# Optimization experiments

Hardware: AMD Instinct MI355X
Metric: run time of the kernel (lower is better)

## Reference

```python
import jax, jax.numpy as jnp
from jax import lax
import numpy as np

D_MODEL = 1024
BATCH = 2
SEQ = 16384
DEPTH = 2
DEC_BATCH = 4
DEC_SEQ = 4096

GRID_W = 64
N_MEM = 256
EPS = 1e-6
CONV_W = 1024
CONV_K = 3
NA_HEADS = 16
NA_HEAD_DIM = 64
NA_W = NA_HEADS * NA_HEAD_DIM
NA_WIN_ROWS = 8
NA_WIN_COLS = 16
LRU_W = 1024
LRU_BLOCKS = 8
LRU_BW = LRU_W // LRU_BLOCKS
LRU_CONV_K = 4
LRU_C = 8.0
SGU_W = 1024
SGU_GROUPS = 8
SGU_GD = SGU_W // SGU_GROUPS
SGU_CHUNK = 128
MEM_HEADS = 4
MEM_HEAD_DIM = 128
MEM_W = MEM_HEADS * MEM_HEAD_DIM
N_EVEN = (DEPTH + 1) // 2
N_ODD = DEPTH // 2
EVEN_SIZES = (CONV_W, CONV_W, CONV_W, CONV_W, NA_W, NA_W, NA_W, NA_W, MEM_W, MEM_W)
ODD_SIZES = (LRU_W, LRU_W, SGU_W, SGU_W, SGU_W, MEM_W, MEM_W)
EVEN_IN = sum(EVEN_SIZES)
ODD_IN = sum(ODD_SIZES)
EVEN_OUT = CONV_W + NA_W + MEM_W
ODD_OUT = LRU_W + SGU_W + MEM_W


def rmsnorm(x, g):
    xf = x.astype(jnp.float32)
    y = xf * lax.rsqrt(jnp.mean(xf * xf, axis=-1, keepdims=True) + EPS)
    return (y * g.astype(jnp.float32)).astype(x.dtype)


def split_cols(z, sizes):
    idx = [int(s) for s in np.cumsum(sizes)[:-1]]
    return jnp.split(z, idx, axis=-1)


def depthwise_conv(x, w, b, pad_left):
    K = w.shape[0]
    T = x.shape[1]
    xp = jnp.pad(x, ((0, 0), (pad_left, K - 1 - pad_left), (0, 0)))
    y = b
    for j in range(K):
        y = y + w[j] * xp[:, j:j + T]
    return y


def neighbourhood_attention(q, k, v, rpb):
    Bsz, T, H, Dh = q.shape
    rows = T // GRID_W
    wr = min(NA_WIN_ROWS, rows)
    qg = q.reshape(Bsz, rows, GRID_W, H, Dh) * (Dh ** -0.5)
    kg = k.reshape(Bsz, rows, GRID_W, H, Dh)
    vg = v.reshape(Bsz, rows, GRID_W, H, Dh)
    col = jnp.arange(GRID_W)
    cstart = jnp.clip(col - NA_WIN_COLS // 2, 0, GRID_W - NA_WIN_COLS)
    col_ok = (col[None, :] >= cstart[:, None]) & (col[None, :] < cstart[:, None] + NA_WIN_COLS)
    dc_idx = jnp.clip(col[None, :] - col[:, None], -(NA_WIN_COLS - 1), NA_WIN_COLS - 1) + NA_WIN_COLS - 1
    rpb32 = rpb.astype(jnp.float32)

    def row_block(r):
        rstart = jnp.clip(r - wr // 2, 0, rows - wr)
        k_blk = lax.dynamic_slice_in_dim(kg, rstart, wr, axis=1)
        v_blk = lax.dynamic_slice_in_dim(vg, rstart, wr, axis=1)
        q_r = lax.dynamic_index_in_dim(qg, r, axis=1, keepdims=False)
        s = jnp.einsum('bchd,bwkhd->bhcwk', q_r, k_blk).astype(jnp.float32)
        dr_idx = rstart + jnp.arange(wr) - r + NA_WIN_ROWS - 1
        bias = rpb32[:, dr_idx[None, :, None], dc_idx[:, None, :]]
        s = jnp.where(col_ok[None, None, :, None, :], s + bias[None], -jnp.inf)
        p = jax.nn.softmax(s, axis=(-2, -1)).astype(v.dtype)
        return jnp.einsum('bhcwk,bwkhd->bchd', p, v_blk)

    out = lax.map(row_block, jnp.arange(rows))
    return jnp.moveaxis(out, 0, 1).reshape(Bsz, T, H * Dh)


def memory_attention(q, mem_k, mem_v):
    Bsz, T = q.shape[:2]
    s = jnp.einsum('bthd,bmhd->bhtm', q, mem_k).astype(jnp.float32) * (MEM_HEAD_DIM ** -0.5)
    p = jax.nn.softmax(s, axis=-1).astype(q.dtype)
    return jnp.einsum('bhtm,bmhd->bthd', p, mem_v).reshape(Bsz, T, MEM_W)


def lru_combine(c1, c2):
    a1, b1 = c1
    a2, b2 = c2
    return a1 * a2, a2 * b1 + b2


def rglru_direction(xc, wa, ba, wi, bi, lam, reverse):
    Bsz, T, _ = xc.shape
    xb = xc.reshape(Bsz, T, LRU_BLOCKS, LRU_BW)
    r = jax.nn.sigmoid(jnp.einsum('btni,nij->btnj', xb, wa.astype(jnp.float32)).reshape(Bsz, T, LRU_W) + ba.astype(jnp.float32))
    i = jax.nn.sigmoid(jnp.einsum('btni,nij->btnj', xb, wi.astype(jnp.float32)).reshape(Bsz, T, LRU_W) + bi.astype(jnp.float32))
    log_a = -LRU_C * r * jax.nn.softplus(-lam.astype(jnp.float32))
    a = jnp.exp(log_a)
    b = jnp.sqrt(-jnp.expm1(2.0 * log_a)) * (i * xc)
    _, h = lax.associative_scan(lru_combine, (a, b), axis=1, reverse=reverse)
    return h


def spatial_gating(u, v, g, ws, bs):
    Bsz, T, _ = v.shape
    vn = rmsnorm(v, g).reshape(Bsz, T // SGU_CHUNK, SGU_CHUNK, SGU_GROUPS, SGU_GD)
    mixed = jnp.einsum('gpq,bnqgd->bnpgd', ws, vn) + bs.T[None, None, :, :, None]
    return u * mixed.reshape(Bsz, T, SGU_W)


def even_mixer(h, mem_k, mem_v, w_in, conv_w, conv_b, rpb, w_out):
    Bsz, T, _ = h.shape
    bg, cg, xv, ga, q, k, v, gb, qm, gm = split_cols(h @ w_in, EVEN_SIZES)
    ya = bg * depthwise_conv(cg * xv, conv_w, conv_b, CONV_K // 2) * jax.nn.silu(ga)
    hs = (Bsz, T, NA_HEADS, NA_HEAD_DIM)
    yb = neighbourhood_attention(q.reshape(hs), k.reshape(hs), v.reshape(hs), rpb) * jax.nn.silu(gb)
    ym = memory_attention(qm.reshape(Bsz, T, MEM_HEADS, MEM_HEAD_DIM), mem_k, mem_v) * jax.nn.silu(gm)
    return jnp.concatenate([ya, yb, ym], axis=-1) @ w_out


def odd_mixer(h, mem_k, mem_v, w_in, conv_w, conv_b, lru_wa, lru_ba, lru_wi, lru_bi, lru_lam,
              sgu_g, sgu_w, sgu_b, w_out):
    Bsz, T, _ = h.shape
    xr, gc, u, v, gd, qm, gm = split_cols(h @ w_in, ODD_SIZES)
    xc = depthwise_conv(xr, conv_w, conv_b, LRU_CONV_K // 2).astype(jnp.float32)
    hc = (rglru_direction(xc, lru_wa[0], lru_ba[0], lru_wi[0], lru_bi[0], lru_lam[0], False)
          + rglru_direction(xc, lru_wa[1], lru_ba[1], lru_wi[1], lru_bi[1], lru_lam[1], True))
    yc = hc.astype(h.dtype) * jax.nn.silu(gc)
    yd = spatial_gating(u, v, sgu_g, sgu_w, sgu_b) * jax.nn.silu(gd)
    ym = memory_attention(qm.reshape(Bsz, T, MEM_HEADS, MEM_HEAD_DIM), mem_k, mem_v) * jax.nn.silu(gm)
    return jnp.concatenate([yc, yd, ym], axis=-1) @ w_out


def trunk(x, mem, norm_g, mem_norm_g, w_mem_kv, ev_w_in, ev_conv_w, ev_conv_b, ev_rpb, ev_w_out,
          od_w_in, od_conv_w, od_conv_b, od_lru_wa, od_lru_ba, od_lru_wi, od_lru_bi, od_lru_lam,
          od_sgu_g, od_sgu_w, od_sgu_b, od_w_out, final_g):
    Bsz, n_mem, _ = mem.shape
    for layer in range(DEPTH):
        mk, mv = split_cols(rmsnorm(mem, mem_norm_g[layer]) @ w_mem_kv[layer], (MEM_W, MEM_W))
        mk = mk.reshape(Bsz, n_mem, MEM_HEADS, MEM_HEAD_DIM)
        mv = mv.reshape(Bsz, n_mem, MEM_HEADS, MEM_HEAD_DIM)
        h = rmsnorm(x, norm_g[layer])
        if layer % 2 == 0:
            e = layer // 2
            x = x + even_mixer(h, mk, mv, ev_w_in[e], ev_conv_w[e], ev_conv_b[e], ev_rpb[e], ev_w_out[e])
        else:
            o = layer // 2
            x = x + odd_mixer(h, mk, mv, od_w_in[o], od_conv_w[o], od_conv_b[o], od_lru_wa[o], od_lru_ba[o],
                              od_lru_wi[o], od_lru_bi[o], od_lru_lam[o], od_sgu_g[o], od_sgu_w[o], od_sgu_b[o],
                              od_w_out[o])
    return rmsnorm(x, final_g)


def setup_inputs(seed: int = 0) -> dict:
    key = jax.random.key(seed)
    ks = jax.random.split(key, 32)
    f32 = jnp.float32

    def nrm(k, shape, scale):
        return jax.random.normal(k, shape, f32) * scale

    a0 = jax.random.uniform(ks[20], (N_ODD, 2, LRU_W), f32, minval=0.9, maxval=0.999)
    return {
        "x_prompt": nrm(ks[0], (BATCH, SEQ, D_MODEL), 1.0),
        "x_sample": nrm(ks[1], (DEC_BATCH, DEC_SEQ, D_MODEL), 1.0),
        "mem_prompt": nrm(ks[2], (BATCH, N_MEM, D_MODEL), 1.0),
        "mem_sample": nrm(ks[3], (DEC_BATCH, N_MEM, D_MODEL), 1.0),
        "norm_g": 1.0 + nrm(ks[4], (DEPTH, D_MODEL), 0.01),
        "mem_norm_g": 1.0 + nrm(ks[5], (DEPTH, D_MODEL), 0.01),
        "w_mem_kv": nrm(ks[6], (DEPTH, D_MODEL, 2 * MEM_W), D_MODEL ** -0.5),
        "ev_w_in": nrm(ks[7], (N_EVEN, D_MODEL, EVEN_IN), D_MODEL ** -0.5),
        "ev_conv_w": nrm(ks[8], (N_EVEN, CONV_K, CONV_W), CONV_K ** -0.5),
        "ev_conv_b": nrm(ks[9], (N_EVEN, CONV_W), 0.01),
        "ev_rpb": nrm(ks[10], (N_EVEN, NA_HEADS, 2 * NA_WIN_ROWS - 1, 2 * NA_WIN_COLS - 1), 0.1),
        "ev_w_out": nrm(ks[11], (N_EVEN, EVEN_OUT, D_MODEL), EVEN_OUT ** -0.5),
        "od_w_in": nrm(ks[12], (N_ODD, D_MODEL, ODD_IN), D_MODEL ** -0.5),
        "od_conv_w": nrm(ks[13], (N_ODD, LRU_CONV_K, LRU_W), LRU_CONV_K ** -0.5),
        "od_conv_b": nrm(ks[14], (N_ODD, LRU_W), 0.01),
        "od_lru_wa": nrm(ks[15], (N_ODD, 2, LRU_BLOCKS, LRU_BW, LRU_BW), LRU_BW ** -0.5),
        "od_lru_ba": nrm(ks[16], (N_ODD, 2, LRU_W), 0.1),
        "od_lru_wi": nrm(ks[17], (N_ODD, 2, LRU_BLOCKS, LRU_BW, LRU_BW), LRU_BW ** -0.5),
        "od_lru_bi": nrm(ks[18], (N_ODD, 2, LRU_W), 0.1),
        "od_lru_lam": jnp.log(a0) - jnp.log1p(-a0),
        "od_sgu_g": 1.0 + nrm(ks[21], (N_ODD, SGU_W), 0.01),
        "od_sgu_w": nrm(ks[22], (N_ODD, SGU_GROUPS, SGU_CHUNK, SGU_CHUNK), SGU_CHUNK ** -0.5),
        "od_sgu_b": 1.0 + nrm(ks[23], (N_ODD, SGU_GROUPS, SGU_CHUNK), 0.01),
        "od_w_out": nrm(ks[24], (N_ODD, ODD_OUT, D_MODEL), ODD_OUT ** -0.5),
        "final_g": 1.0 + nrm(ks[25], (D_MODEL,), 0.01),
    }


def reference(x_prompt, x_sample, mem_prompt, mem_sample, norm_g, mem_norm_g, w_mem_kv, ev_w_in, ev_conv_w,
              ev_conv_b, ev_rpb, ev_w_out, od_w_in, od_conv_w, od_conv_b, od_lru_wa, od_lru_ba, od_lru_wi,
              od_lru_bi, od_lru_lam, od_sgu_g, od_sgu_w, od_sgu_b, od_w_out, final_g):
    y_prompt = trunk(x_prompt, mem_prompt, norm_g, mem_norm_g, w_mem_kv, ev_w_in, ev_conv_w, ev_conv_b, ev_rpb,
                     ev_w_out, od_w_in, od_conv_w, od_conv_b, od_lru_wa, od_lru_ba, od_lru_wi, od_lru_bi,
                     od_lru_lam, od_sgu_g, od_sgu_w, od_sgu_b, od_w_out, final_g)
    y_sample = trunk(x_sample, mem_sample, norm_g, mem_norm_g, w_mem_kv, ev_w_in, ev_conv_w, ev_conv_b, ev_rpb,
                     ev_w_out, od_w_in, od_conv_w, od_conv_b, od_lru_wa, od_lru_ba, od_lru_wi, od_lru_bi,
                     od_lru_lam, od_sgu_g, od_sgu_w, od_sgu_b, od_w_out, final_g)
    return (y_prompt, y_sample)
```

## Files before the change

kernel.hip:

```cpp
#include <hip/hip_runtime.h>
#include <hip/hip_cooperative_groups.h>
#include <cstdio>
namespace cg = cooperative_groups;
namespace pg8 {
#define PG8_LAS __attribute__((address_space(3)))
typedef unsigned short bf16_t;
typedef short bf16x8 __attribute__((ext_vector_type(8)));
typedef float f32x4 __attribute__((ext_vector_type(4)));
typedef unsigned u32x4 __attribute__((ext_vector_type(4)));
constexpr int BM = 256, BK = 64, HALF = 128, HTB = HALF * BK * 2  , STAGE_BYTES = 8 * HTB, NXCD = 8, WGM = 8;

__host__ __device__ __forceinline__ int lds_byte(int r, int c) { const int st = (r >> 4) * 2 + (c >> 5), rr = r & 15, cc = c & 31, ob = rr * 64 + cc * 2; return st * 1024 + (ob ^ (((ob >> 9) & 1) << 5)); }
__host__ __device__ __forceinline__ void stage_rc(int b, int& R, int& C) { const int st = b / 1024, sb = b % 1024, swz = sb ^ (((sb >> 9) & 1) << 5); R = (st >> 1) * 16 + swz / 64; C = (st & 1) * 32 + (swz % 64) / 2; }
__host__ __device__ __forceinline__ int perm32(int rho) { const int n = rho >> 4, i = rho & 15; return 8 * (i >> 2) + 4 * n + (i & 3); }

struct Unit { int pm, pn; };
struct Gemm { const bf16_t* A; const bf16_t* Bt; int M, N, K; };

struct StaticOrder {
    int nM, nN, nwg, G, c;
    __host__ __device__ void init(int M, int N, int G_, int c_) { nM = M / BM; nN = N / BM; nwg = nM * nN; G = G_; c = c_; }
    __host__ __device__ bool next(int i, Unit& u) const {
        const long L = (long)i * G + c; if (L >= nwg) return false;
        int wgid = (int)L; { const int q = nwg / NXCD, r = nwg % NXCD, xcd = wgid % NXCD, off = wgid / NXCD; wgid = (xcd < r ? xcd * (q + 1) : r * (q + 1) + (xcd - r) * q) + off; }
// ... 179 lines not shown
__device__ __forceinline__ unsigned xb_xcc_id() { return (unsigned)__builtin_amdgcn_s_getreg((3 << 11) | 20) & 0xFu; }
#define XB_SPIN(cond, bar) do { unsigned _sp = 0; while (cond) { __builtin_amdgcn_s_sleep(1); \
    if ((++_sp & 255u) == 0u) { if (xb_ld(&(bar)[XB_TMO])) break; if (_sp > XB_SPIN_CAP) { atomicAdd(&(bar)[XB_TMO], 1u); break; } } } } while (0)

struct XcdBarrier {
    unsigned* bar; unsigned x;
    volatile LAS unsigned* st;
};

__device__ __forceinline__ XcdBarrier xcd_barrier_post(unsigned* bar, volatile LAS unsigned* st) {
    XcdBarrier b; b.bar = bar; b.x = xb_xcc_id(); b.st = st;
    if (threadIdx.x == 0) (void)xb_add(&bar[XB_XCNT(b.x)], 1u);
    return b;
}
__device__ __forceinline__ void xcd_barrier_complete(unsigned* bar, unsigned x, unsigned& nloc, unsigned& nx) {
    const unsigned G = gridDim.x * gridDim.y * gridDim.z;
    unsigned sum, cnt, mine, sp = 0u;
    for (;;) {
        sum = 0u; cnt = 0u; mine = 0u;
#pragma unroll
        for (unsigned j = 0; j < 16; ++j) { const unsigned c = xb_ld(&bar[XB_XCNT(j)]); sum += c; cnt += (c > 0u) ? 1u : 0u; mine = (j == x) ? c : mine; }
        if (sum == G) break;
        __builtin_amdgcn_s_sleep(1);
        if ((++sp & 255u) == 0u) { if (xb_ld(&bar[XB_TMO])) break; if (sp > XB_SPIN_CAP) { atomicAdd(&bar[XB_TMO], 1u); break; } }
    }
    nloc = mine > 0u ? mine : 1u; nx = cnt > 0u ? cnt : 1u;
}

__device__ __forceinline__ void xcd_barrier(const XcdBarrier& b) {
    asm volatile("s_waitcnt vmcnt(0)" ::: "memory");
    __syncthreads();
    if (threadIdx.x == 0) {
        unsigned* bar = b.bar;
        __builtin_amdgcn_s_waitcnt(0);
        unsigned nloc = b.st[0], nx = b.st[1];
        if (nloc == 0u) { xcd_barrier_complete(bar, b.x, nloc, nx); b.st[0] = nloc; b.st[1] = nx; }
        const unsigned old = xb_add(&bar[XB_XSUB(b.x)], 1u);
        const unsigned gen = old / nloc;
        if (old + 1u == (gen + 1u) * nloc) {
            __builtin_amdgcn_fence(__ATOMIC_RELEASE, "agent");
            asm volatile("s_waitcnt vmcnt(0)" ::: "memory");
            const unsigned og = xb_add(&bar[XB_TOP], 1u);
            const unsigned tg = og / nx;
            if (og + 1u == (tg + 1u) * nx) xb_add(&bar[XB_TOPGEN], 1u);
            else XB_SPIN(xb_ld(&bar[XB_TOPGEN]) == tg, bar);
            __builtin_amdgcn_fence(__ATOMIC_ACQUIRE, "agent");
            xb_add(&bar[XB_XGEN(b.x)], 1u);
            asm volatile("s_waitcnt vmcnt(0)" ::: "memory");
        } else {
            XB_SPIN(xb_ld(&bar[XB_XGEN(b.x)]) == gen, bar);
            __builtin_amdgcn_fence(__ATOMIC_ACQUIRE, "agent");
            asm volatile("s_waitcnt vmcnt(0)" ::: "memory");
        }
    }
    __syncthreads();
}

using pg8::bf16_t; using pg8::bf16x8; using pg8::f32x4;
typedef unsigned u32x2_t __attribute__((ext_vector_type(2)));
typedef unsigned u32x4_t __attribute__((ext_vector_type(4)));

constexpr int DM = 1024, SEG = 16384, LDZ = 8192, LDY = 2560;
constexpr float EPS = 1e-6f;
constexpr int LDS_BYTES = 131072 + 64;
constexpr size_t WS_WIN_E = 0;
constexpr size_t WS_WIN_O = WS_WIN_E + (size_t)9216 * 1024 * 2;
constexpr size_t WS_WOUT_E = WS_WIN_O + (size_t)6144 * 1024 * 2;
constexpr size_t WS_WOUT_O = WS_WOUT_E + (size_t)1024 * 2560 * 2;
constexpr size_t WS_WKV = WS_WOUT_O + (size_t)1024 * 2560 * 2;
constexpr size_t WS_LRUW = WS_WKV + (size_t)2 * 1024 * 1024 * 2;
constexpr size_t WS_SGUW = WS_LRUW + (size_t)2 * 2 * 8 * 128 * 128 * 2;
constexpr size_t WS_MEMN = WS_SGUW + (size_t)8 * 128 * 128 * 2;
constexpr size_t WS_MK = WS_MEMN + (size_t)2 * 1536 * 1024 * 2;
constexpr size_t WS_MVT = WS_MK + (size_t)2 * 1536 * 512 * 2;
constexpr size_t WS_H = WS_MVT + (size_t)2 * 512 * 1536 * 2;
constexpr size_t WS_Z = WS_H + (size_t)SEG * 1024 * 2;
constexpr size_t WS_VT = WS_Z + (size_t)SEG * LDZ * 2;
constexpr size_t WS_Y = WS_VT + (size_t)1024 * SEG * 2;
constexpr size_t WS_AGG = WS_Y + (size_t)SEG * LDY * 2;
constexpr size_t WS_CARRY = WS_AGG + (size_t)2 * 128 * 1024 * 2 * 4;
constexpr size_t WS_RSTD = WS_CARRY + (size_t)2 * 128 * 1024 * 4;
constexpr size_t WS_PART = WS_RSTD + (size_t)SEG * 4;
constexpr size_t WS_BAR = WS_PART + (size_t)8 * SEG * 4;
constexpr size_t WS_END = WS_BAR + 16384;

struct Params { const float* in[25]; float* out; unsigned char* ws; };

__device__ __forceinline__ float bf2f(unsigned short b) { return __uint_as_float(((unsigned)b) << 16); }
__device__ __forceinline__ unsigned short f2bf(float f) { unsigned u = __float_as_uint(f); u += 0x7FFFu + ((u >> 16) & 1u); return (unsigned short)(u >> 16); }
__device__ __forceinline__ float bflo(unsigned w) { return __uint_as_float(w << 16); }
__device__ __forceinline__ float bfhi(unsigned w) { return __uint_as_float(w & 0xffff0000u); }
__device__ __forceinline__ unsigned pk2(float lo, float hi) { return pg8::cvt_pk_bf16(lo, hi); }
__device__ __forceinline__ float frcp(float x) { return __builtin_amdgcn_rcpf(x); }
__device__ __forceinline__ float silu(float x) { return x * frcp(1.0f + __expf(-x)); }
__device__ __forceinline__ float sigm(float x) { return frcp(1.0f + __expf(-x)); }
__device__ __forceinline__ float wave_sum(float v) {
#pragma unroll
    for (int o = 1; o < 64; o <<= 1) v += __shfl_xor(v, o);
    return v;
}
__device__ __forceinline__ f32x4 mfma16(bf16x8 a, bf16x8 b, f32x4 c) { return __builtin_amdgcn_mfma_f32_16x16x32_bf16(a, b, c, 0, 0, 0); }
__device__ __forceinline__ bf16x8 ld8(const bf16_t* p) { return *(const bf16x8*)p; }
__device__ __forceinline__ bf16x8 pack8(const float (&v)[8]) {
    u32x4_t w; w.x = pk2(v[0], v[1]); w.y = pk2(v[2], v[3]); w.z = pk2(v[4], v[5]); w.w = pk2(v[6], v[7]);
    return __builtin_bit_cast(bf16x8, w);
}

__device__ __forceinline__ void transpose_tile(const float* src, int R, int C, bf16_t* dst, int tile, float* lds) {
    const int ntc = C >> 6, tr = tile / ntc, tc = tile - tr * ntc, r0 = tr * 64, c0 = tc * 64;
    const int tx = threadIdx.x & 63, ty = threadIdx.x >> 6;
#pragma unroll
    for (int i = 0; i < 8; ++i) { const int r = ty + 8 * i; lds[r * 65 + tx] = src[(size_t)(r0 + r) * C + c0 + tx]; }
    __syncthreads();
#pragma unroll
    for (int i = 0; i < 8; ++i) { const int c = ty + 8 * i; dst[(size_t)(c0 + c) * R + r0 + tx] = f2bf(lds[tx * 65 + c]); }
    __syncthreads();
}

__device__ __forceinline__ void rms_row_bf16(const float* xrow, const float* g, bf16_t* orow, int lane) {
    const f32x4* xr = (const f32x4*)xrow + lane; f32x4 v[4]; float s = 0.f;
#pragma unroll
    for (int j = 0; j < 4; ++j) { v[j] = xr[64 * j]; s += (v[j].x * v[j].x + v[j].y * v[j].y) + (v[j].z * v[j].z + v[j].w * v[j].w); }
    const float rstd = __builtin_amdgcn_rsqf(wave_sum(s) * (1.0f / 1024.0f) + EPS);
    const f32x4* gr = (const f32x4*)g + lane; u32x2_t* o8 = (u32x2_t*)orow + lane;
#pragma unroll
    for (int j = 0; j < 4; ++j) { const f32x4 gg = gr[64 * j]; u32x2_t o; o.x = pk2(v[j].x * rstd * gg.x, v[j].y * rstd * gg.y); o.y = pk2(v[j].z * rstd * gg.z, v[j].w * rstd * gg.w); o8[64 * j] = o; }
}
__device__ __forceinline__ void rms_row_f32(float* xrow, const float* g, int lane) {
    f32x4* xr = (f32x4*)xrow + lane; f32x4 v[4]; float s = 0.f;
#pragma unroll
    for (int j = 0; j < 4; ++j) { v[j] = xr[64 * j]; s += (v[j].x * v[j].x + v[j].y * v[j].y) + (v[j].z * v[j].z + v[j].w * v[j].w); }
    const float rstd = __builtin_amdgcn_rsqf(wave_sum(s) * (1.0f / 1024.0f) + EPS);
    const f32x4* gr = (const f32x4*)g + lane;
#pragma unroll
    for (int j = 0; j < 4; ++j) { const f32x4 gg = gr[64 * j]; f32x4 o; o.x = v[j].x * rstd * gg.x; o.y = v[j].y * rstd * gg.y; o.z = v[j].z * rstd * gg.z; o.w = v[j].w * rstd * gg.w; xr[64 * j] = o; }
}

__device__ __forceinline__ void conv_even_item(const bf16_t* z, const float* cw, const float* cb, bf16_t* y, int t, int T, int lane) {
    const int s = t & (T - 1);
#pragma unroll
    for (int half = 0; half < 2; ++half) {
        const int c0 = half * 512 + lane * 8;
        const bf16_t* zr = z + (size_t)t * LDZ + c0;
        const u32x4_t bg = *(const u32x4_t*)(zr), ga = *(const u32x4_t*)(zr + 3072);
        const u32x4_t cg1 = *(const u32x4_t*)(zr + 1024), xv1 = *(const u32x4_t*)(zr + 2048);
        u32x4_t cg0 = {0, 0, 0, 0}, xv0 = {0, 0, 0, 0}, cg2 = {0, 0, 0, 0}, xv2 = {0, 0, 0, 0};
        if (s > 0) { cg0 = *(const u32x4_t*)(zr - LDZ + 1024); xv0 = *(const u32x4_t*)(zr - LDZ + 2048); }
        if (s < T - 1) { cg2 = *(const u32x4_t*)(zr + LDZ + 1024); xv2 = *(const u32x4_t*)(zr + LDZ + 2048); }
        float w0[8], w1[8], w2[8], bb[8];
#pragma unroll
        for (int e = 0; e < 8; e += 4) {
            const f32x4 a = *(const f32x4*)(cw + c0 + e), b = *(const f32x4*)(cw + 1024 + c0 + e), c = *(const f32x4*)(cw + 2048 + c0 + e), d = *(const f32x4*)(cb + c0 + e);
#pragma unroll
            for (int k = 0; k < 4; ++k) { w0[e + k] = a[k]; w1[e + k] = b[k]; w2[e + k] = c[k]; bb[e + k] = d[k]; }
        }
        float o[8];
#pragma unroll
        for (int k = 0; k < 4; ++k) {
            const float p0l = bflo(cg0[k]) * bflo(xv0[k]), p0h = bfhi(cg0[k]) * bfhi(xv0[k]);
            const float p1l = bflo(cg1[k]) * bflo(xv1[k]), p1h = bfhi(cg1[k]) * bfhi(xv1[k]);
            const float p2l = bflo(cg2[k]) * bflo(xv2[k]), p2h = bfhi(cg2[k]) * bfhi(xv2[k]);
            const float cl = bb[2 * k] + w0[2 * k] * p0l + w1[2 * k] * p1l + w2[2 * k] * p2l;
            const float ch = bb[2 * k + 1] + w0[2 * k + 1] * p0h + w1[2 * k + 1] * p1h + w2[2 * k + 1] * p2h;
            o[2 * k] = bflo(bg[k]) * cl * silu(bflo(ga[k]));
            o[2 * k + 1] = bfhi(bg[k]) * ch * silu(bfhi(ga[k]));
        }
        u32x4_t w; w.x = pk2(o[0], o[1]); w.y = pk2(o[2], o[3]); w.z = pk2(o[4], o[5]); w.w = pk2(o[6], o[7]);
// ... 127 lines not shown
    for (int gi = 0; gi < 2; ++gi) {
        const int tok = tokr + (wid + 8 * gi) * 16 + fr;
        const bf16_t* qp = z + (size_t)tok * LDZ + qcol + h * 128 + fq * 8;
        bf16x8 q[4];
#pragma unroll
        for (int ks = 0; ks < 4; ++ks) q[ks] = ld8(qp + ks * 32);
        u32x2_t gr[8];
#pragma unroll
        for (int dt = 0; dt < 8; ++dt) gr[dt] = *(const u32x2_t*)(z + (size_t)tok * LDZ + gcol + h * 128 + dt * 16 + fq * 4);
        float s[8][8];
        float mx = -1e30f;
#pragma unroll
        for (int kb = 0; kb < 8; ++kb) {
            f32x4 a0 = {0.f, 0.f, 0.f, 0.f}, a1 = {0.f, 0.f, 0.f, 0.f};
#pragma unroll
            for (int ks = 0; ks < 4; ++ks) {
                const LAS unsigned char* kp = kbase + kb * 8192 + ((ks ^ hi) << 6);
                a0 = mfma16(*(const LAS bf16x8*)kp, q[ks], a0); a1 = mfma16(*(const LAS bf16x8*)(kp + 1024), q[ks], a1);
            }
#pragma unroll
            for (int e = 0; e < 8; ++e) { s[kb][e] = (e < 4 ? a0[e & 3] : a1[e & 3]) * 0.08838834764831845f; mx = fmaxf(mx, s[kb][e]); }
        }
        mx = fmaxf(mx, __shfl_xor(mx, 16)); mx = fmaxf(mx, __shfl_xor(mx, 32));
        float sum = 0.f;
#pragma unroll
        for (int kb = 0; kb < 8; ++kb)
#pragma unroll
            for (int e = 0; e < 8; ++e) { const float p = __expf(s[kb][e] - mx); s[kb][e] = p; sum += p; }
        sum += __shfl_xor(sum, 16); sum += __shfl_xor(sum, 32);
        f32x4 o[8];
#pragma unroll
        for (int dt = 0; dt < 8; ++dt) o[dt] = (f32x4){0.f, 0.f, 0.f, 0.f};
#pragma unroll
        for (int kb = 0; kb < 8; ++kb) {
            const bf16x8 pf = pack8(s[kb]);
            const LAS unsigned char* vp = vbase + (((kb ^ hi) & 7) << 6);
#pragma unroll
            for (int dt = 0; dt < 8; ++dt) o[dt] = mfma16(*(const LAS bf16x8*)(vp + dt * 8192), pf, o[dt]);
        }
        const float inv = frcp(sum);
#pragma unroll
        for (int dt = 0; dt < 8; ++dt) {
            const int d4 = dt * 16 + fq * 4;
            u32x2_t ow;
            ow.x = pk2(o[dt][0] * inv * silu(bflo(gr[dt].x)), o[dt][1] * inv * silu(bfhi(gr[dt].x)));
            ow.y = pk2(o[dt][2] * inv * silu(bflo(gr[dt].y)), o[dt][3] * inv * silu(bfhi(gr[dt].y)));
            *(u32x2_t*)(y + (size_t)tok * LDY + 2048 + h * 128 + d4) = ow;
        }
    }
}

template <int CTRL> __device__ __forceinline__ float dppf(float oldv, float src) {
    return __int_as_float(__builtin_amdgcn_update_dpp(__float_as_int(oldv), __float_as_int(src), CTRL, 0xf, 0xf, false));
}
template <int DIR> __device__ __forceinline__ void scan16(float& A, float& B) {
    constexpr int BASE = DIR == 0 ? 0x110 : 0x100;
    { const float ap = dppf<BASE + 1>(1.f, A), bp = dppf<BASE + 1>(0.f, B); B = A * bp + B; A = A * ap; }
    { const float ap = dppf<BASE + 2>(1.f, A), bp = dppf<BASE + 2>(0.f, B); B = A * bp + B; A = A * ap; }
    { const float ap = dppf<BASE + 4>(1.f, A), bp = dppf<BASE + 4>(0.f, B); B = A * bp + B; A = A * ap; }
    { const float ap = dppf<BASE + 8>(1.f, A), bp = dppf<BASE + 8>(0.f, B); B = A * bp + B; A = A * ap; }
}
struct LruW { bf16x8 Wa[4], Wi[4]; float ba[4], bi[4], c8[4]; };
struct LruX { bf16x8 x[2][4]; u32x2_t xr[2]; };
__device__ __forceinline__ void lru_loadw(LruW& W, const bf16_t* lruw, const float* ba_, const float* bi_, const float* lam_, int dir, int blk, int w, int ch4, int lane) {
    const int fr = lane & 15, fq = lane >> 4;
    const bf16_t* wa = lruw + ((size_t)((0 * 2 + dir) * 8 + blk) * 128 + w * 16 + fr) * 128 + fq * 8;
    const bf16_t* wi = lruw + ((size_t)((1 * 2 + dir) * 8 + blk) * 128 + w * 16 + fr) * 128 + fq * 8;
#pragma unroll
    for (int ks = 0; ks < 4; ++ks) { W.Wa[ks] = ld8(wa + ks * 32); W.Wi[ks] = ld8(wi + ks * 32); }
    const f32x4 a = *(const f32x4*)(ba_ + dir * 1024 + ch4), b = *(const f32x4*)(bi_ + dir * 1024 + ch4), l = *(const f32x4*)(lam_ + dir * 1024 + ch4);
#pragma unroll
    for (int jj = 0; jj < 4; ++jj) { W.ba[jj] = a[jj]; W.bi[jj] = b[jj]; W.c8[jj] = -8.0f * log1pf(__expf(-l[jj])); }
}
__device__ __forceinline__ void lru_loadx(LruX& X, const bf16_t* xc, int tok0, int blk, int ch4, int lane) {
    const int fr = lane & 15, fq = lane >> 4;
#pragma unroll
    for (int t = 0; t < 2; ++t) {
        const bf16_t* xp = xc + (size_t)(tok0 + t * 16 + fr) * 1024;
#pragma unroll
        for (int ks = 0; ks < 4; ++ks) X.x[t][ks] = ld8(xp + blk * 128 + fq * 8 + ks * 32);
        X.xr[t] = *(const u32x2_t*)(xp + ch4);
    }
}
template <int DIR, bool FINAL> __device__ __forceinline__ void lru_tile(const bf16x8 (&Xf)[4], const u32x2_t xr, const LruW& W, int lane, float (&hin)[4], float (&arun)[4], float (&hout)[4]) {
    f32x4 accR = {0.f, 0.f, 0.f, 0.f}, accI = {0.f, 0.f, 0.f, 0.f};
#pragma unroll
    for (int ks = 0; ks < 4; ++ks) { accR = mfma16(W.Wa[ks], Xf[ks], accR); accI = mfma16(W.Wi[ks], Xf[ks], accI); }
    const float xv[4] = {bflo(xr.x), bfhi(xr.x), bflo(xr.y), bfhi(xr.y)};
    const int src = (lane & 48) + (DIR == 0 ? 15 : 0);
#pragma unroll
    for (int jj = 0; jj < 4; ++jj) {
        const float rg = sigm(accR[jj] + W.ba[jj]), ig = sigm(accI[jj] + W.bi[jj]);
        float A = __expf(W.c8[jj] * rg);
        float B = __builtin_amdgcn_sqrtf(fmaxf(1.0f - A * A, 0.f)) * (ig * xv[jj]);
        scan16<DIR>(A, B);
        const float hval = A * hin[jj] + B;
        hout[jj] = hval;
        hin[jj] = __shfl(hval, src);
        if (!FINAL) arun[jj] *= __shfl(A, src);
    }
}
template <bool FINAL> __device__ __forceinline__ void lru_item(const bf16_t* xc, const bf16_t* z, const bf16_t* lruw, const float* ba_, const float* bi_, const float* lam_,
                                                               float* agg, const float* carry, bf16_t* y, int item, int lane) {
    const int cgi = item & 63, chunk = item >> 6, blk = cgi >> 3, w = cgi & 7;
    const int fr = lane & 15, fq = lane >> 4;
    const int ch4 = blk * 128 + w * 16 + fq * 4;
    const int tokc = chunk * 128;
    LruX X[2]; LruW W0;
    lru_loadw(W0, lruw, ba_, bi_, lam_, 0, blk, w, ch4, lane);
    lru_loadx(X[0], xc, tokc, blk, ch4, lane);
    unsigned hf[8][2];
    float hin[4], arun[4];
#pragma unroll
    for (int jj = 0; jj < 4; ++jj) { hin[jj] = FINAL ? carry[(size_t)(0 * 128 + chunk) * 1024 + ch4 + jj] : 0.f; arun[jj] = 1.f; }
#pragma unroll
    for (int bi = 0; bi < 8; ++bi) {
        __builtin_amdgcn_sched_barrier(0);
        const int slot = bi < 4 ? (bi & 1) : ((bi + 1) & 1);
        const int pair = bi < 4 ? bi : 7 - bi;
        if (bi + 1 < 8 && bi + 1 != 4) {
            const int nslot = (bi + 1) < 4 ? ((bi + 1) & 1) : ((bi + 2) & 1);
            const int npair = (bi + 1) < 4 ? (bi + 1) : 7 - (bi + 1);
            lru_loadx(X[nslot], xc, tokc + npair * 32, blk, ch4, lane);
        }
        if (bi == 4) {
            lru_loadw(W0, lruw, ba_, bi_, lam_, 1, blk, w, ch4, lane);
            if (!FINAL && fr == 0) {
#pragma unroll
                for (int jj = 0; jj < 4; ++jj) { float2 v; v.x = arun[jj]; v.y = hin[jj]; *(float2*)(agg + ((size_t)(0 * 128 + chunk) * 1024 + ch4 + jj) * 2) = v; }
            }
#pragma unroll
            for (int jj = 0; jj < 4; ++jj) { hin[jj] = FINAL ? carry[(size_t)(1 * 128 + chunk) * 1024 + ch4 + jj] : 0.f; arun[jj] = 1.f; }
        }
#pragma unroll
        for (int k = 0; k < 2; ++k) {
            const int t = bi < 4 ? k : 1 - k;
            const int tt = 2 * pair + t;
            float hv[4];
            if (bi < 4) lru_tile<0, FINAL>(X[slot].x[t], X[slot].xr[t], W0, lane, hin, arun, hv);
            else lru_tile<1, FINAL>(X[slot].x[t], X[slot].xr[t], W0, lane, hin, arun, hv);
            if (FINAL) {
                if (bi < 4) {
                    hf[tt][0] = pk2(hv[0], hv[1]); hf[tt][1] = pk2(hv[2], hv[3]);
                } else {
                    const int tok = tokc + tt * 16 + fr;
                    const u32x2_t gr = *(const u32x2_t*)(z + (size_t)tok * LDZ + 1024 + ch4);
                    const float gc[4] = {bflo(gr.x), bfhi(gr.x), bflo(gr.y), bfhi(gr.y)};
                    const float hfv[4] = {bflo(hf[tt][0]), bfhi(hf[tt][0]), bflo(hf[tt][1]), bfhi(hf[tt][1])};
                    float o[4];
#pragma unroll
                    for (int jj = 0; jj < 4; ++jj) o[jj] = (hfv[jj] + hv[jj]) * silu(gc[jj]);
                    u32x2_t ow; ow.x = pk2(o[0], o[1]); ow.y = pk2(o[2], o[3]);
                    *(u32x2_t*)(y + (size_t)tok * LDY + ch4) = ow;
                }
            }
        }
    }
    if (!FINAL && fr == 0) {
#pragma unroll
        for (int jj = 0; jj < 4; ++jj) { float2 v; v.x = arun[jj]; v.y = hin[jj]; *(float2*)(agg + ((size_t)(1 * 128 + chunk) * 1024 + ch4 + jj) * 2) = v; }
    }
}
__device__ __forceinline__ void carry_phase(const float* agg, float* carry, int nseq, int gtid, int gthreads) {
    const int nc = 128 / nseq;
    for (int idx = gtid; idx < 2 * nseq * 1024; idx += gthreads) {
        const int ch = idx & 1023, rest = idx >> 10, dir = rest & 1, sq = rest >> 1, base = sq * nc;
        float h = 0.f;
#pragma unroll 8
        for (int c = 0; c < nc; ++c) {
            const int C = base + (dir == 0 ? c : nc - 1 - c);
            const size_t o = (size_t)(dir * 128 + C) * 1024 + ch;
            const float2 ah = *(const float2*)(agg + o * 2);
            carry[o] = h;
            h = ah.x * h + ah.y;
        }
    }
}

__device__ __forceinline__ void sgu_item(const bf16_t* vT, const float* rstd, const bf16_t* z, const bf16_t* sguw, const float* sgu_g, const float* sgu_b, bf16_t* y, int item, int lane) {
    const int dd = item & 7, g = (item >> 3) & 7, n = item >> 6;
    const int fr = lane & 15, fq = lane >> 4;
    const int tokc = n * 128;
    const bf16_t* ap = vT + (size_t)(g * 128 + dd * 16 + fr) * SEG + tokc + fq * 8;
    bf16x8 Af[4];
#pragma unroll
    for (int ks = 0; ks < 4; ++ks) {
        const u32x4_t raw = *(const u32x4_t*)(ap + ks * 32);
        const f32x4 r0 = *(const f32x4*)(rstd + tokc + ks * 32 + fq * 8), r1 = *(const f32x4*)(rstd + tokc + ks * 32 + fq * 8 + 4);
        u32x4_t w;
        w.x = pk2(bflo(raw.x) * r0[0], bfhi(raw.x) * r0[1]); w.y = pk2(bflo(raw.y) * r0[2], bfhi(raw.y) * r0[3]);
        w.z = pk2(bflo(raw.z) * r1[0], bfhi(raw.z) * r1[1]); w.w = pk2(bflo(raw.w) * r1[2], bfhi(raw.w) * r1[3]);
        Af[ks] = __builtin_bit_cast(bf16x8, w);
    }
    const int ch4 = g * 128 + dd * 16 + fq * 4;
    const f32x4 g4 = *(const f32x4*)(sgu_g + ch4);
#pragma unroll
    for (int pt = 0; pt < 8; ++pt) {
        const int p = pt * 16 + fr;
        const bf16_t* bp = sguw + (size_t)(g * 128 + p) * 128 + fq * 8;
        f32x4 acc = {0.f, 0.f, 0.f, 0.f};
#pragma unroll
        for (int ks = 0; ks < 4; ++ks) acc = mfma16(Af[ks], ld8(bp + ks * 32), acc);
        const int tok = tokc + p;
        const float bsv = sgu_b[g * 128 + p];
        const u32x2_t ur = *(const u32x2_t*)(z + (size_t)tok * LDZ + 2048 + ch4), gr = *(const u32x2_t*)(z + (size_t)tok * LDZ + 3072 + ch4);
        const float uu[4] = {bflo(ur.x), bfhi(ur.x), bflo(ur.y), bfhi(ur.y)}, gd[4] = {bflo(gr.x), bfhi(gr.x), bflo(gr.y), bfhi(gr.y)};
        float o[4];
#pragma unroll
        for (int jj = 0; jj < 4; ++jj) o[jj] = uu[jj] * (acc[jj] * g4[jj] + bsv) * silu(gd[jj]);
        u32x2_t ow; ow.x = pk2(o[0], o[1]); ow.y = pk2(o[2], o[3]);
        *(u32x2_t*)(y + (size_t)tok * LDY + 1024 + ch4) = ow;
    }
}

__global__ void __launch_bounds__(512, 2) fwd_megakernel(Params P) {
    extern __shared__ __attribute__((aligned(16))) unsigned char shm[];
    cg::grid_group grid = cg::this_grid();
    PG8_LAS unsigned char* lds = (PG8_LAS unsigned char*)shm;
    const int G = gridDim.x, NW = G * 8;
#define FRESH_TID() int tid = threadIdx.x; asm volatile("" : "+v"(tid)); const int lane = tid & 63, wid = tid >> 6, gw = blockIdx.x * 8 + wid; (void)lane; (void)gw
    unsigned char* ws = P.ws;
    bf16_t* WIN_E = (bf16_t*)(ws + WS_WIN_E); bf16_t* WIN_O = (bf16_t*)(ws + WS_WIN_O);
    bf16_t* WOUT_E = (bf16_t*)(ws + WS_WOUT_E); bf16_t* WOUT_O = (bf16_t*)(ws + WS_WOUT_O);
    bf16_t* WKV = (bf16_t*)(ws + WS_WKV); bf16_t* LRUW = (bf16_t*)(ws + WS_LRUW); bf16_t* SGUW = (bf16_t*)(ws + WS_SGUW);
    bf16_t* MEMN = (bf16_t*)(ws + WS_MEMN); bf16_t* MK = (bf16_t*)(ws + WS_MK); bf16_t* MVT = (bf16_t*)(ws + WS_MVT);
    bf16_t* H = (bf16_t*)(ws + WS_H); bf16_t* Z = (bf16_t*)(ws + WS_Z); bf16_t* VT = (bf16_t*)(ws + WS_VT); bf16_t* Y = (bf16_t*)(ws + WS_Y);
    float* AGG = (float*)(ws + WS_AGG); float* CARRY = (float*)(ws + WS_CARRY); float* RSTD = (float*)(ws + WS_RSTD); float* PART = (float*)(ws + WS_PART);

    unsigned* BAR = (unsigned*)(ws + WS_BAR);
    volatile LAS unsigned* xst = (volatile LAS unsigned*)(lds + 131072);
    {
        FRESH_TID();
        if (tid < 2) xst[tid] = 0u;
        if (blockIdx.x == 0) for (int i = tid; i < XCD_BAR_WORDS; i += 512) BAR[i] = 0u;
        float* scr = (float*)shm;
        constexpr int I0 = 16 * 144, I1 = 16 * 96, I2 = 40 * 16, I3 = 40 * 16, I4 = 256, I5 = 256, I6 = 64, I7 = 64;
        constexpr int NIT = I0 + I1 + I2 + I3 + I4 + I5 + I6 + I7;
        for (int it = blockIdx.x; it < NIT; it += G) {
            int r = it;
            if (r < I0) { transpose_tile(P.in[7], 1024, 9216, WIN_E, r, scr); continue; } r -= I0;
            if (r < I1) { transpose_tile(P.in[12], 1024, 6144, WIN_O, r, scr); continue; } r -= I1;
            if (r < I2) { transpose_tile(P.in[11], 2560, 1024, WOUT_E, r, scr); continue; } r -= I2;
            if (r < I3) { transpose_tile(P.in[23], 2560, 1024, WOUT_O, r, scr); continue; } r -= I3;
            if (r < I4) { transpose_tile(P.in[6], 1024, 1024, WKV, r, scr); continue; } r -= I4;
            if (r < I5) { transpose_tile(P.in[6] + (size_t)1024 * 1024, 1024, 1024, WKV + (size_t)1024 * 1024, r, scr); continue; } r -= I5;
            if (r < I6) { const int m = r >> 2; transpose_tile(P.in[15] + (size_t)m * 16384, 128, 128, LRUW + (size_t)m * 16384, r & 3, scr); continue; } r -= I6;
            { const int m = r >> 2; transpose_tile(P.in[17] + (size_t)m * 16384, 128, 128, LRUW + (size_t)(16 + m) * 16384, r & 3, scr); }
        }
        for (int i = blockIdx.x * 512 + tid; i < 8 * 128 * 128; i += G * 512) SGUW[i] = f2bf(P.in[21][i]);
        for (int it = gw; it < 2 * 1536; it += NW) {
            const int l = it / 1536, row = it - l * 1536;
            const float* src = row < 512 ? P.in[2] + (size_t)row * 1024 : P.in[3] + (size_t)(row - 512) * 1024;
            rms_row_bf16(src, P.in[5] + l * 1024, MEMN + ((size_t)l * 1536 + row) * 1024, lane);
        }
    }

    grid.sync();
    const XcdBarrier xb = xcd_barrier_post(BAR, xst);
    for (int seg = 0; seg < 3; ++seg) {
        const float* xin = seg < 2 ? P.in[0] + (size_t)seg * SEG * 1024 : P.in[1];
        float* xout = P.out + (size_t)seg * SEG * 1024;
        const int T = seg < 2 ? 16384 : 4096, nseq = seg < 2 ? 1 : 4;

        { FRESH_TID();
        for (int it = gw; it < SEG; it += NW) rms_row_bf16(xin + (size_t)it * 1024, P.in[4], H + (size_t)it * 1024, lane); }
        xcd_barrier(xb);

        {
            pg8::Gemm g; g.A = H; g.Bt = WIN_E; g.M = SEG; g.N = 8192; g.K = 1024;
            pg8::SkipOrder S; S.init(SEG, 8192, G, blockIdx.x); S.skip_from = 24; S.skip_n = 4;
            pg8::EpiZ E; E.O = Z; E.ldc = LDZ; E.skip_from = 24; E.skip_n = 4; E.colsq = nullptr; E.colsq_ld = 0;
            pg8::gemm_phase(lds, g, S, E);
        }
        {
            pg8::Gemm g; g.A = WIN_E + (size_t)6144 * 1024; g.Bt = H; g.M = 1024; g.N = SEG; g.K = 1024;
            pg8::SkipOrder S; S.init(1024, SEG, G, blockIdx.x); S.skip_from = 1 << 20; S.skip_n = 0;
            pg8::EpiZ E; E.O = VT; E.ldc = SEG; E.skip_from = 1 << 20; E.skip_n = 0; E.colsq = nullptr; E.colsq_ld = 0;
            pg8::gemm_phase(lds, g, S, E);
        }
        if (seg == 0) {
#pragma unroll 1
            for (int l = 0; l < 2; ++l) {
                {
                    pg8::Gemm g; g.A = MEMN + (size_t)l * 1536 * 1024; g.Bt = WKV + (size_t)l * 1024 * 1024; g.M = 1536; g.N = 512; g.K = 1024;
                    pg8::SkipOrder S; S.init(1536, 512, G, (blockIdx.x + G - (32 * l) % G) % G); S.skip_from = 1 << 20; S.skip_n = 0;
                    pg8::EpiZ E; E.O = MK + (size_t)l * 1536 * 512; E.ldc = 512; E.skip_from = 1 << 20; E.skip_n = 0; E.colsq = nullptr; E.colsq_ld = 0;
                    pg8::gemm_phase(lds, g, S, E);
                }
                {
                    pg8::Gemm g; g.A = WKV + (size_t)l * 1024 * 1024 + (size_t)512 * 1024; g.Bt = MEMN + (size_t)l * 1536 * 1024; g.M = 512; g.N = 1536; g.K = 1024;
                    pg8::SkipOrder S; S.init(512, 1536, G, (blockIdx.x + G - (32 * l + 16) % G) % G); S.skip_from = 1 << 20; S.skip_n = 0;
                    pg8::EpiZ E; E.O = MVT + (size_t)l * 512 * 1536; E.ldc = 1536; E.skip_from = 1 << 20; E.skip_n = 0; E.colsq = nullptr; E.colsq_ld = 0;
                    pg8::gemm_phase(lds, g, S, E);
                }
            }
        }
        xcd_barrier(xb);

        { FRESH_TID();
        for (int u = blockIdx.x; u < 256; u += G) mem_unit(Z, 7168, 7680, MK, MVT, Y, u, seg, lds, tid);
        __syncthreads();
        LAS float* rpbL = (LAS float*)lds;
        for (int i = tid; i < 16 * 15 * 31; i += 512) rpbL[i] = P.in[10][i];
        __syncthreads();
        for (int it = gw; it < 16384 + 16384; it += NW) {
            if (it < 16384) na_item(Z, VT, Y, rpbL, it, T, lane);
            else conv_even_item(Z, P.in[8], P.in[9], Y, it - 16384, T, lane);
        } }
        xcd_barrier(xb);

        {
            pg8::Gemm g; g.A = Y; g.Bt = WOUT_E; g.M = SEG; g.N = 1024; g.K = 2560;
            pg8::StaticOrder S; S.init(SEG, 1024, G, blockIdx.x);
            pg8::EpiRes E; E.xin = xin; E.out = xout;
            pg8::gemm_phase(lds, g, S, E);
        }
        xcd_barrier(xb);

        { FRESH_TID();
        for (int it = gw; it < SEG; it += NW) rms_row_bf16(xout + (size_t)it * 1024, P.in[4] + 1024, H + (size_t)it * 1024, lane); }
        xcd_barrier(xb);

        {
            pg8::Gemm g; g.A = H; g.Bt = WIN_O; g.M = SEG; g.N = 5120; g.K = 1024;
            pg8::SkipOrder S; S.init(SEG, 5120, G, blockIdx.x); S.skip_from = 12; S.skip_n = 4;
            pg8::EpiZ E; E.O = Z; E.ldc = LDZ; E.skip_from = 12; E.skip_n = 4; E.colsq = nullptr; E.colsq_ld = 0;
            pg8::gemm_phase(lds, g, S, E);
        }
        {
            pg8::Gemm g; g.A = WIN_O + (size_t)3072 * 1024; g.Bt = H; g.M = 1024; g.N = SEG; g.K = 1024;
            pg8::SkipOrder S; S.init(1024, SEG, G, blockIdx.x); S.skip_from = 1 << 20; S.skip_n = 0;
            pg8::EpiZ E; E.O = VT; E.ldc = SEG; E.skip_from = 1 << 20; E.skip_n = 0; E.colsq = PART; E.colsq_ld = SEG;
            pg8::gemm_phase(lds, g, S, E);
        }
        xcd_barrier(xb);

        { FRESH_TID();
        for (int it = gw; it < SEG + 256; it += NW) {
            if (it < SEG) conv_odd_item(Z, P.in[13], P.in[14], H, it, T, lane);
            else rstd_item(PART, RSTD, it - SEG, lane);
        } }
        xcd_barrier(xb);

        { FRESH_TID();
        for (int u = blockIdx.x; u < 256; u += G) mem_unit(Z, 4096, 4608, MK + (size_t)1536 * 512, MVT + (size_t)512 * 1536, Y, u, seg, lds, tid);
        for (int it = gw; it < 8192 + 8192; it += NW) {
            if (it < 8192) lru_item<false>(H, Z, LRUW, P.in[16], P.in[18], P.in[19], AGG, CARRY, Y, it, lane);
            else sgu_item(VT, RSTD, Z, SGUW, P.in[20], P.in[22], Y, it - 8192, lane);
        } }
        xcd_barrier(xb);

        { FRESH_TID(); carry_phase(AGG, CARRY, nseq, blockIdx.x * 512 + tid, G * 512); }
        xcd_barrier(xb);

        { FRESH_TID();
        for (int it = gw; it < 8192; it += NW) lru_item<true>(H, Z, LRUW, P.in[16], P.in[18], P.in[19], AGG, CARRY, Y, it, lane); }
        xcd_barrier(xb);

        {
            pg8::Gemm g; g.A = Y; g.Bt = WOUT_O; g.M = SEG; g.N = 1024; g.K = 2560;
            pg8::StaticOrder S; S.init(SEG, 1024, G, blockIdx.x);
            pg8::EpiRes E; E.xin = xout; E.out = xout;
            pg8::gemm_phase(lds, g, S, E);
        }
        xcd_barrier(xb);

        { FRESH_TID();
        for (int it = gw; it < SEG; it += NW) rms_row_f32(xout + (size_t)it * 1024, P.in[24], lane); }
    }
}

extern "C" void kernel_launch(void* const* d_in, const int* in_sizes, int n_in, void* d_out, int out_size, void* d_ws, size_t ws_size, hipStream_t stream) {
    static int grid_blocks = 0;
    if (grid_blocks == 0) {
        if (n_in != 25 || ws_size < WS_END) { fprintf(stderr, "kernel_launch: need 25 inputs and %zu bytes of workspace; got %d, %zu\n", (size_t)WS_END, n_in, ws_size); grid_blocks = -1; return; }
        int dev = 0, cus = 0, per_cu = 0;
        hipGetDevice(&dev);
        hipDeviceGetAttribute(&cus, hipDeviceAttributeMultiprocessorCount, dev);
        hipFuncSetAttribute((const void*)fwd_megakernel, hipFuncAttributeMaxDynamicSharedMemorySize, LDS_BYTES);
        hipOccupancyMaxActiveBlocksPerMultiprocessor(&per_cu, (const void*)fwd_megakernel, 512, LDS_BYTES);
        if (per_cu < 1) { fprintf(stderr, "kernel_launch: occupancy query says %d blocks per CU\n", per_cu); grid_blocks = -1; return; }
        grid_blocks = cus;
    }
    if (grid_blocks < 0) return;
    Params p{};
    for (int i = 0; i < 25; ++i) p.in[i] = (const float*)d_in[i];
    p.out = (float*)d_out; p.ws = (unsigned char*)d_ws;
    void* args[] = {&p};
    hipError_t e = hipLaunchCooperativeKernel((const void*)fwd_megakernel, dim3(grid_blocks), dim3(512), args, LDS_BYTES, stream);
    if (e != hipSuccess) fprintf(stderr, "cooperative launch failed: %s (grid %d)\n", hipGetErrorString(e), grid_blocks);
}
```

Measured before the change: 4.202 ms.

## Cache LRU log-decay and input terms to skip gate recompute; XCD-local NA scheduling

The first LRU pass now stores the per-token log-decay and scaled input (packed as fp16 pairs) to a new workspace buffer. The final pass reads them back and replays only the scan with the carry, so it no longer reloads X and weights or reruns the gate MFMAs and sigmoids. The neighbourhood-attention loop is also split from the conv loop. When the grid is 256 blocks, NA items are remapped so each XCD handles a contiguous range of items, aiming for better L2 locality. This costs extra memory traffic for the fp16 buffer and adds fp16 precision loss in the recurrence terms.

```diff
diff --git a/kernel.hip b/kernel.hip
--- a/kernel.hip
+++ b/kernel.hip
@@ -285,7 +285,8 @@
 constexpr size_t WS_RSTD = WS_CARRY + (size_t)2 * 128 * 1024 * 4;
 constexpr size_t WS_PART = WS_RSTD + (size_t)SEG * 4;
 constexpr size_t WS_BAR = WS_PART + (size_t)8 * SEG * 4;
-constexpr size_t WS_END = WS_BAR + 16384;
+constexpr size_t WS_LAB = WS_BAR + 16384;
+constexpr size_t WS_END = WS_LAB + (size_t)2 * SEG * 1024 * 4;
 
 struct Params { const float* in[25]; float* out; unsigned char* ws; };
 
@@ -579,7 +580,7 @@
         X.xr[t] = *(const u32x2_t*)(xp + ch4);
     }
 }
-template <int DIR, bool FINAL> __device__ __forceinline__ void lru_tile(const bf16x8 (&Xf)[4], const u32x2_t xr, const LruW& W, int lane, float (&hin)[4], float (&arun)[4], float (&hout)[4]) {
+template <int DIR, bool FINAL> __device__ __forceinline__ void lru_tile(const bf16x8 (&Xf)[4], const u32x2_t xr, const LruW& W, int lane, float (&hin)[4], float (&arun)[4], float (&hout)[4], unsigned (&lab)[4]) {
     f32x4 accR = {0.f, 0.f, 0.f, 0.f}, accI = {0.f, 0.f, 0.f, 0.f};
 #pragma unroll
     for (int ks = 0; ks < 4; ++ks) { accR = mfma16(W.Wa[ks], Xf[ks], accR); accI = mfma16(W.Wi[ks], Xf[ks], accI); }
@@ -588,8 +589,10 @@
 #pragma unroll
     for (int jj = 0; jj < 4; ++jj) {
         const float rg = sigm(accR[jj] + W.ba[jj]), ig = sigm(accI[jj] + W.bi[jj]);
-        float A = __expf(W.c8[jj] * rg);
+        const float la = W.c8[jj] * rg;
+        float A = __expf(la);
         float B = __builtin_amdgcn_sqrtf(fmaxf(1.0f - A * A, 0.f)) * (ig * xv[jj]);
+        lab[jj] = __builtin_bit_cast(unsigned, __builtin_amdgcn_cvt_pkrtz(la, B));
         scan16<DIR>(A, B);
         const float hval = A * hin[jj] + B;
         hout[jj] = hval;
@@ -598,7 +601,7 @@
     }
 }
 template <bool FINAL> __device__ __forceinline__ void lru_item(const bf16_t* xc, const bf16_t* z, const bf16_t* lruw, const float* ba_, const float* bi_, const float* lam_,
-                                                               float* agg, const float* carry, bf16_t* y, int item, int lane) {
+                                                               float* agg, const float* carry, bf16_t* y, unsigned* labuf, int item, int lane) {
     const int cgi = item & 63, chunk = item >> 6, blk = cgi >> 3, w = cgi & 7;
     const int fr = lane & 15, fq = lane >> 4;
     const int ch4 = blk * 128 + w * 16 + fq * 4;
@@ -633,9 +636,11 @@
         for (int k = 0; k < 2; ++k) {
             const int t = bi < 4 ? k : 1 - k;
             const int tt = 2 * pair + t;
-            float hv[4];
-            if (bi < 4) lru_tile<0, FINAL>(X[slot].x[t], X[slot].xr[t], W0, lane, hin, arun, hv);
-            else lru_tile<1, FINAL>(X[slot].x[t], X[slot].xr[t], W0, lane, hin, arun, hv);
+            float hv[4]; unsigned lab[4];
+            if (bi < 4) lru_tile<0, FINAL>(X[slot].x[t], X[slot].xr[t], W0, lane, hin, arun, hv, lab);
+            else lru_tile<1, FINAL>(X[slot].x[t], X[slot].xr[t], W0, lane, hin, arun, hv, lab);
+            if (!FINAL) { u32x4_t lw; lw.x = lab[0]; lw.y = lab[1]; lw.z = lab[2]; lw.w = lab[3];
+                *(u32x4_t*)(labuf + ((((size_t)(bi < 4 ? 0 : 1) * 128 + chunk) * 64 + cgi) * 8 + (2 * pair + t)) * 256 + lane * 4) = lw; }
             if (FINAL) {
                 if (bi < 4) {
                     hf[tt][0] = pk2(hv[0], hv[1]); hf[tt][1] = pk2(hv[2], hv[3]);
@@ -656,6 +661,59 @@
     if (!FINAL && fr == 0) {
 #pragma unroll
         for (int jj = 0; jj < 4; ++jj) { float2 v; v.x = arun[jj]; v.y = hin[jj]; *(float2*)(agg + ((size_t)(1 * 128 + chunk) * 1024 + ch4 + jj) * 2) = v; }
+    }
+}
+__device__ __forceinline__ void lru_final_item(const unsigned* labuf, const bf16_t* z, const float* carry, bf16_t* y, int item, int lane) {
+    typedef _Float16 h2_t __attribute__((ext_vector_type(2)));
+    const int cgi = item & 63, chunk = item >> 6;
+    const int fr = lane & 15, fq = lane >> 4;
+    const int ch4 = cgi * 16 + fq * 4, tokc = chunk * 128;
+    u32x4_t L[2][8]; u32x2_t gr[8];
+#pragma unroll
+    for (int d = 0; d < 2; ++d)
+#pragma unroll
+        for (int tt = 0; tt < 8; ++tt) L[d][tt] = *(const u32x4_t*)(labuf + ((((size_t)d * 128 + chunk) * 64 + cgi) * 8 + tt) * 256 + lane * 4);
+#pragma unroll
+    for (int tt = 0; tt < 8; ++tt) gr[tt] = *(const u32x2_t*)(z + (size_t)(tokc + tt * 16 + fr) * LDZ + 1024 + ch4);
+    float hf[8][4];
+    {
+        float hin[4];
+#pragma unroll
+        for (int jj = 0; jj < 4; ++jj) hin[jj] = carry[(size_t)(0 * 128 + chunk) * 1024 + ch4 + jj];
+        const int src = (lane & 48) + 15;
+#pragma unroll
+        for (int tt = 0; tt < 8; ++tt)
+#pragma unroll
+            for (int jj = 0; jj < 4; ++jj) {
+                const unsigned wv = L[0][tt][jj]; const h2_t v = __builtin_bit_cast(h2_t, wv);
+                float A = __expf((float)v.x), B = (float)v.y;
+                scan16<0>(A, B);
+                const float hval = A * hin[jj] + B;
+                hf[tt][jj] = hval; hin[jj] = __shfl(hval, src);
+            }
+    }
+    {
+        float hin[4];
+#pragma unroll
+        for (int jj = 0; jj < 4; ++jj) hin[jj] = carry[(size_t)(1 * 128 + chunk) * 1024 + ch4 + jj];
+        const int src = (lane & 48);
+#pragma unroll
+        for (int s = 0; s < 8; ++s) {
+            const int tt = 7 - s;
+            float o[4];
+#pragma unroll
+            for (int jj = 0; jj < 4; ++jj) {
+                const unsigned wv = L[1][tt][jj]; const h2_t v = __builtin_bit_cast(h2_t, wv);
+                float A = __expf((float)v.x), B = (float)v.y;
+                scan16<1>(A, B);
+                const float hval = A * hin[jj] + B;
+                hin[jj] = __shfl(hval, src);
+                o[jj] = hf[tt][jj] + hval;
+            }
+            const float gc[4] = {bflo(gr[tt].x), bfhi(gr[tt].x), bflo(gr[tt].y), bfhi(gr[tt].y)};
+            u32x2_t ow; ow.x = pk2(o[0] * silu(gc[0]), o[1] * silu(gc[1])); ow.y = pk2(o[2] * silu(gc[2]), o[3] * silu(gc[3]));
+            *(u32x2_t*)(y + (size_t)(tokc + tt * 16 + fr) * LDY + ch4) = ow;
+        }
     }
 }
 __device__ __forceinline__ void carry_phase(const float* agg, float* carry, int nseq, int gtid, int gthreads) {
@@ -722,7 +780,7 @@
     bf16_t* WKV = (bf16_t*)(ws + WS_WKV); bf16_t* LRUW = (bf16_t*)(ws + WS_LRUW); bf16_t* SGUW = (bf16_t*)(ws + WS_SGUW);
     bf16_t* MEMN = (bf16_t*)(ws + WS_MEMN); bf16_t* MK = (bf16_t*)(ws + WS_MK); bf16_t* MVT = (bf16_t*)(ws + WS_MVT);
     bf16_t* H = (bf16_t*)(ws + WS_H); bf16_t* Z = (bf16_t*)(ws + WS_Z); bf16_t* VT = (bf16_t*)(ws + WS_VT); bf16_t* Y = (bf16_t*)(ws + WS_Y);
-    float* AGG = (float*)(ws + WS_AGG); float* CARRY = (float*)(ws + WS_CARRY); float* RSTD = (float*)(ws + WS_RSTD); float* PART = (float*)(ws + WS_PART);
+    float* AGG = (float*)(ws + WS_AGG); float* CARRY = (float*)(ws + WS_CARRY); float* RSTD = (float*)(ws + WS_RSTD); float* PART = (float*)(ws + WS_PART); unsigned* LAB = (unsigned*)(ws + WS_LAB);
 
     unsigned* BAR = (unsigned*)(ws + WS_BAR);
     volatile LAS unsigned* xst = (volatile LAS unsigned*)(lds + 131072);
@@ -800,10 +858,16 @@
         LAS float* rpbL = (LAS float*)lds;
         for (int i = tid; i < 16 * 15 * 31; i += 512) rpbL[i] = P.in[10][i];
         __syncthreads();
-        for (int it = gw; it < 16384 + 16384; it += NW) {
-            if (it < 16384) na_item(Z, VT, Y, rpbL, it, T, lane);
-            else conv_even_item(Z, P.in[8], P.in[9], Y, it - 16384, T, lane);
-        } }
+        if (G == 256) {
+            const int xcd = blockIdx.x & 7, lw = (blockIdx.x >> 3) * 8 + wid;
+#pragma unroll 1
+            for (int k = 0; k < 8; ++k) { const int li = k * 256 + lw; na_item(Z, VT, Y, rpbL, (xcd * 32 + (li >> 6)) * 64 + (li & 63), T, lane); }
+        } else {
+#pragma unroll 1
+            for (int it = gw; it < 16384; it += NW) na_item(Z, VT, Y, rpbL, it, T, lane);
+        }
+        for (int it = gw; it < 16384; it += NW) conv_even_item(Z, P.in[8], P.in[9], Y, it, T, lane);
+        }
         xcd_barrier(xb);
 
         {
@@ -842,7 +906,7 @@
         { FRESH_TID();
         for (int u = blockIdx.x; u < 256; u += G) mem_unit(Z, 4096, 4608, MK + (size_t)1536 * 512, MVT + (size_t)512 * 1536, Y, u, seg, lds, tid);
         for (int it = gw; it < 8192 + 8192; it += NW) {
-            if (it < 8192) lru_item<false>(H, Z, LRUW, P.in[16], P.in[18], P.in[19], AGG, CARRY, Y, it, lane);
+            if (it < 8192) lru_item<false>(H, Z, LRUW, P.in[16], P.in[18], P.in[19], AGG, CARRY, Y, LAB, it, lane);
             else sgu_item(VT, RSTD, Z, SGUW, P.in[20], P.in[22], Y, it - 8192, lane);
         } }
         xcd_barrier(xb);
@@ -851,7 +915,7 @@
         xcd_barrier(xb);
 
         { FRESH_TID();
-        for (int it = gw; it < 8192; it += NW) lru_item<true>(H, Z, LRUW, P.in[16], P.in[18], P.in[19], AGG, CARRY, Y, it, lane); }
+        for (int it = gw; it < 8192; it += NW) lru_final_item(LAB, Z, CARRY, Y, it, lane); }
         xcd_barrier(xb);
 
         {
```

Measured after the change: 4.156 ms. About the same (-1.1%).
